# Optimization experiments

Measured on AMD Instinct MI355X. Metric: run time of the kernel, lower is better.

## Reference

```python
"""Hybrid chunk-causal streaming-encoder trunk: DEPTH post-norm (DeepNorm) residual layers.

Even layers: stick-breaking attention heads || multi-head latent attention heads (MLA, decoupled rotary key).
Odd layers : sliding-window grouped-query attention with sinks + ALiBi || forgetting attention (FoX) heads.
Each layer uses one combined input projection whose columns are split among all head groups, plus a
SiLU gate path of the full mixing width; gated head outputs are concatenated into one output projection.
x <- LayerNorm(alpha * x + mixer(x)).  16 learned meta tokens are prepended and dropped at the end.

Inputs : x (BATCH, SEQ, D_MODEL) float32 plus per-layer parameters (see setup_inputs).
Output : (BATCH, SEQ, D_MODEL).
"""
import jax, jax.numpy as jnp
from jax import lax

D_MODEL = 1024
BATCH = 8
SEQ = 4096
DEPTH = 4

CHUNK = 64
N_META = 16
Q_BLOCK = 128
HEAD_DIM = 64
SB_HEADS = 8
MLA_HEADS = 8
MLA_NOPE = 64
MLA_ROPE = 32
MLA_V = 64
MLA_Q_RANK = 256
MLA_KV_RANK = 256
ROPE_BASE = 10000.0
SWA_HEADS = 8
SWA_KV_HEADS = 2
WINDOW = 128
WINDOW_CHUNKS = WINDOW // CHUNK
BAND_BACK = WINDOW + CHUNK
FOX_HEADS = 8
FORGET_BIAS_INIT = 3.0

A_WIDTH = SB_HEADS * HEAD_DIM
B_WIDTH = MLA_HEADS * MLA_V
C_WIDTH = SWA_HEADS * HEAD_DIM
C_KV_WIDTH = SWA_KV_HEADS * HEAD_DIM
D_WIDTH = FOX_HEADS * HEAD_DIM
EVEN_WIDTH = A_WIDTH + B_WIDTH
ODD_WIDTH = C_WIDTH + D_WIDTH
EVEN_IN = 3 * A_WIDTH + MLA_Q_RANK + MLA_KV_RANK + MLA_ROPE + EVEN_WIDTH
ODD_IN = C_WIDTH + 2 * C_KV_WIDTH + 3 * D_WIDTH + FOX_HEADS + ODD_WIDTH
N_EVEN = (DEPTH + 1) // 2
N_ODD = DEPTH // 2

DN_ALPHA = (2 * DEPTH) ** 0.25
DN_BETA = (8 * DEPTH) ** -0.25
LN_EPS = 1e-5
RMS_EPS = 1e-6
NEG = -1e30


def _split(t, sizes):
    out, start = [], 0
    for w in sizes:
        out.append(t[..., start:start + w])
        start += w
    return out


def _layer_norm(x, g, b):
    xf = x.astype(jnp.float32)
    mu = jnp.mean(xf, -1, keepdims=True)
    var = jnp.mean(jnp.square(xf - mu), -1, keepdims=True)
    return ((xf - mu) * lax.rsqrt(var + LN_EPS) * g.astype(jnp.float32) + b.astype(jnp.float32)).astype(x.dtype)


def _rms_norm(x, g):
    xf = x.astype(jnp.float32)
    return (xf * lax.rsqrt(jnp.mean(xf * xf, -1, keepdims=True) + RMS_EPS) * g.astype(jnp.float32)).astype(x.dtype)


def _rope(x, pos):
    half = x.shape[-1] // 2
    inv = ROPE_BASE ** (-jnp.arange(half, dtype=jnp.float32) / half)
    ang = pos.astype(jnp.float32)[:, None] * inv[None, :]
    cos = jnp.cos(ang)[None, :, None, :]
    sin = jnp.sin(ang)[None, :, None, :]
    xf = x.astype(jnp.float32)
    x1, x2 = xf[..., :half], xf[..., half:]
    return jnp.concatenate([x1 * cos - x2 * sin, x2 * cos + x1 * sin], -1).astype(x.dtype)


def _chunk_index(pos):
    return jnp.where(pos < N_META, 0, 1 + (pos - N_META) // CHUNK)


def _alibi_slopes(n):
    return jnp.asarray([2.0 ** (-8.0 * (h + 1) / n) for h in range(n)], dtype=jnp.float32)


def _stick_breaking(q, k, v):
    n = q.shape[1]
    scale = HEAD_DIM ** -0.5
    outs = []
    for q0 in range(0, n, Q_BLOCK):
        q1 = q0 + Q_BLOCK
        z = jnp.einsum('bqhd,bkhd->bhqk', q[:, q0:q1], k[:, :q1]).astype(jnp.float32) * scale
        past = jnp.arange(q1)[None, :] < jnp.arange(q0, q1)[:, None]
        log_stay = jnp.where(past, jax.nn.log_sigmoid(-z), 0.0)
        log_after = lax.cumsum(log_stay, axis=3, reverse=True) - log_stay
        w = jnp.where(past, jnp.exp(jax.nn.log_sigmoid(z) + log_after), 0.0)
        outs.append(jnp.einsum('bhqk,bkhd->bqhd', w.astype(v.dtype), v[:, :q1]))
    return jnp.concatenate(outs, axis=1)


def _mla(q_nope, q_rope, k_nope, k_rope, v, chunk):
    n = q_nope.shape[1]
    scale = (MLA_NOPE + MLA_ROPE) ** -0.5
    outs = []
    for q0 in range(0, n, Q_BLOCK):
        q1 = q0 + Q_BLOCK
        k1 = min(n, q1 + CHUNK)
        s = (jnp.einsum('bqhd,bkhd->bhqk', q_nope[:, q0:q1], k_nope[:, :k1])
             + jnp.einsum('bqhr,bkr->bhqk', q_rope[:, q0:q1], k_rope[:, :k1])).astype(jnp.float32) * scale
        vis = chunk[None, :k1] <= chunk[q0:q1, None]
        p = jax.nn.softmax(jnp.where(vis, s, NEG), axis=-1)
        outs.append(jnp.einsum('bhqk,bkhd->bqhd', p.astype(v.dtype), v[:, :k1]))
    return jnp.concatenate(outs, axis=1)


def _swa_sinks(q, k, v, sinks, chunk):
    b, n, hq, d = q.shape
    group = SWA_HEADS // SWA_KV_HEADS
    qg = q.reshape(b, n, SWA_KV_HEADS, group, d)
    slopes = _alibi_slopes(SWA_HEADS).reshape(SWA_KV_HEADS, group)
    sink = sinks.astype(jnp.float32).reshape(SWA_KV_HEADS, group)
    scale = HEAD_DIM ** -0.5
    outs = []
    for q0 in range(0, n, Q_BLOCK):
        q1 = q0 + Q_BLOCK
        k0 = max(N_META, q0 - BAND_BACK)
        k1 = min(n, q1 + CHUNK)
        kidx = jnp.concatenate([jnp.arange(N_META), jnp.arange(k0, k1)])
        kk = jnp.concatenate([k[:, :N_META], k[:, k0:k1]], axis=1)
        vv = jnp.concatenate([v[:, :N_META], v[:, k0:k1]], axis=1)
        tq = jnp.arange(q0, q1)
        dist = jnp.abs(tq[:, None] - kidx[None, :]).astype(jnp.float32)
        s = (jnp.einsum('bqgnd,bkgd->bgnqk', qg[:, q0:q1], kk).astype(jnp.float32) * scale
             - slopes[:, :, None, None] * dist)
        ct = chunk[q0:q1][:, None]
        cs = chunk[kidx][None, :]
        vis = (cs <= ct) & ((ct - cs <= WINDOW_CHUNKS) | (kidx[None, :] < N_META))
        s = jnp.where(vis, s, NEG)
        sink_col = jnp.broadcast_to(sink[None, :, :, None, None], s.shape[:-1] + (1,))
        p = jax.nn.softmax(jnp.concatenate([s, sink_col], axis=-1), axis=-1)[..., :-1]
        o = jnp.einsum('bgnqk,bkgd->bqgnd', p.astype(v.dtype), vv)
        outs.append(o.reshape(b, q1 - q0, hq, d))
    return jnp.concatenate(outs, axis=1)


def _forgetting(q, k, v, log_f):
    n = q.shape[1]
    scale = HEAD_DIM ** -0.5
    cum = jnp.cumsum(log_f, axis=1).transpose(0, 2, 1)
    outs = []
    for q0 in range(0, n, Q_BLOCK):
        q1 = q0 + Q_BLOCK
        s = (jnp.einsum('bqhd,bkhd->bhqk', q[:, q0:q1], k[:, :q1]).astype(jnp.float32) * scale
             + cum[:, :, q0:q1, None] - cum[:, :, None, :q1])
        vis = jnp.arange(q1)[None, :] <= jnp.arange(q0, q1)[:, None]
        p = jax.nn.softmax(jnp.where(vis, s, NEG), axis=-1)
        outs.append(jnp.einsum('bhqk,bkhd->bqhd', p.astype(v.dtype), v[:, :q1]))
    return jnp.concatenate(outs, axis=1)


def _even_mixer(h, w_in, g_cq, g_ckv, w_uq, w_ukv, w_out, chunk):
    b, n, _ = h.shape
    proj = h @ w_in
    qa, ka, va, cq, ckv, kr, gate = _split(
        proj, [A_WIDTH, A_WIDTH, A_WIDTH, MLA_Q_RANK, MLA_KV_RANK, MLA_ROPE, EVEN_WIDTH])
    heads = lambda t, nh: t.reshape(b, n, nh, -1)
    o_a = _stick_breaking(heads(qa, SB_HEADS), heads(ka, SB_HEADS), heads(va, SB_HEADS))
    pos = jnp.arange(n)
    q = (_rms_norm(cq, g_cq) @ w_uq).reshape(b, n, MLA_HEADS, MLA_NOPE + MLA_ROPE)
    kv = (_rms_norm(ckv, g_ckv) @ w_ukv).reshape(b, n, MLA_HEADS, MLA_NOPE + MLA_V)
    q_rope = _rope(q[..., MLA_NOPE:], pos)
    k_rope = _rope(kr[:, :, None, :], pos)[:, :, 0]
    o_b = _mla(q[..., :MLA_NOPE], q_rope, kv[..., :MLA_NOPE], k_rope, kv[..., MLA_NOPE:], chunk)
    mixed = jnp.concatenate([o_a.reshape(b, n, A_WIDTH), o_b.reshape(b, n, B_WIDTH)], axis=-1)
    return (mixed * jax.nn.silu(gate)) @ w_out


def _odd_mixer(h, w_in, b_forget, sinks, w_out, chunk):
    b, n, _ = h.shape
    proj = h @ w_in
    qc, kc, vc, qd, kd, vd, fz, gate = _split(
        proj, [C_WIDTH, C_KV_WIDTH, C_KV_WIDTH, D_WIDTH, D_WIDTH, D_WIDTH, FOX_HEADS, ODD_WIDTH])
    heads = lambda t, nh: t.reshape(b, n, nh, -1)
    o_c = _swa_sinks(heads(qc, SWA_HEADS), heads(kc, SWA_KV_HEADS), heads(vc, SWA_KV_HEADS), sinks, chunk)
    log_f = jax.nn.log_sigmoid(fz.astype(jnp.float32) + b_forget.astype(jnp.float32))
    o_d = _forgetting(heads(qd, FOX_HEADS), heads(kd, FOX_HEADS), heads(vd, FOX_HEADS), log_f)
    mixed = jnp.concatenate([o_c.reshape(b, n, C_WIDTH), o_d.reshape(b, n, D_WIDTH)], axis=-1)
    return (mixed * jax.nn.silu(gate)) @ w_out


def setup_inputs(seed: int = 0) -> dict:
    key = jax.random.key(seed)
    ks = jax.random.split(key, 15)
    nrm = lambda k, shape, scale: jax.random.normal(k, shape, jnp.float32) * scale
    return {
        'x': nrm(ks[0], (BATCH, SEQ, D_MODEL), 1.0),
        'meta_tokens': nrm(ks[1], (N_META, D_MODEL), 1.0),
        'w_in_even': nrm(ks[2], (N_EVEN, D_MODEL, EVEN_IN), D_MODEL ** -0.5),
        'g_cq': 1.0 + nrm(ks[3], (N_EVEN, MLA_Q_RANK), 0.02),
        'g_ckv': 1.0 + nrm(ks[4], (N_EVEN, MLA_KV_RANK), 0.02),
        'w_uq': nrm(ks[5], (N_EVEN, MLA_Q_RANK, MLA_HEADS * (MLA_NOPE + MLA_ROPE)), MLA_Q_RANK ** -0.5),
        'w_ukv': nrm(ks[6], (N_EVEN, MLA_KV_RANK, MLA_HEADS * (MLA_NOPE + MLA_V)), MLA_KV_RANK ** -0.5),
        'w_out_even': nrm(ks[7], (N_EVEN, EVEN_WIDTH, D_MODEL), DN_BETA * EVEN_WIDTH ** -0.5),
        'w_in_odd': nrm(ks[8], (N_ODD, D_MODEL, ODD_IN), D_MODEL ** -0.5),
        'b_forget': FORGET_BIAS_INIT + nrm(ks[9], (N_ODD, FOX_HEADS), 0.1),
        'sink_logits': nrm(ks[10], (N_ODD, SWA_HEADS), 0.5),
        'w_out_odd': nrm(ks[11], (N_ODD, ODD_WIDTH, D_MODEL), DN_BETA * ODD_WIDTH ** -0.5),
        'ln_gain': 1.0 + nrm(ks[12], (DEPTH, D_MODEL), 0.02),
        'ln_bias': nrm(ks[13], (DEPTH, D_MODEL), 0.02),
    }


def reference(x, meta_tokens, w_in_even, g_cq, g_ckv, w_uq, w_ukv, w_out_even,
              w_in_odd, b_forget, sink_logits, w_out_odd, ln_gain, ln_bias):
    b, s, d = x.shape
    n = s + N_META
    n_pad = -(-n // Q_BLOCK) * Q_BLOCK
    h = jnp.concatenate([jnp.broadcast_to(meta_tokens[None].astype(x.dtype), (b, N_META, d)), x,
                         jnp.zeros((b, n_pad - n, d), x.dtype)], axis=1)
    chunk = _chunk_index(jnp.arange(n_pad))
    for layer in range(DEPTH):
        i = layer // 2
        if layer % 2 == 0:
            y = _even_mixer(h, w_in_even[i], g_cq[i], g_ckv[i], w_uq[i], w_ukv[i], w_out_even[i], chunk)
        else:
            y = _odd_mixer(h, w_in_odd[i], b_forget[i], sink_logits[i], w_out_odd[i], chunk)
        h = _layer_norm(DN_ALPHA * h + y, ln_gain[layer], ln_bias[layer])
    return h[:, N_META:N_META + s]
```

## Files before the change

kernel.hip:

```cpp
#include <hip/hip_runtime.h>
#include <hip/hip_cooperative_groups.h>
#include <cstdio>
#include <cstdint>
namespace cg = cooperative_groups;

#define LAS __attribute__((address_space(3)))
typedef unsigned short bf16_t;
typedef short bf16x8 __attribute__((ext_vector_type(8)));
typedef short s16x4 __attribute__((ext_vector_type(4)));
typedef float f32x4 __attribute__((ext_vector_type(4)));
typedef float f32x16 __attribute__((ext_vector_type(16)));
typedef unsigned u32x2 __attribute__((ext_vector_type(2)));
typedef unsigned u32x4 __attribute__((ext_vector_type(4)));

constexpr int DM = 1024, NB = 8, SEQ = 4096, NMETA = 16;
constexpr int POFF = 48;
constexpr int LPAD = 4160;
constexpr int T = NB * LPAD;
constexpr int NMT = T / 256;
constexpr int NIN = 3328;
constexpr int SRC_EVEN_IN = 3104, SRC_ODD_IN = 3336;
constexpr int NUNIT_SEQ = LPAD / 32;
constexpr float LOG2E = 1.4426950408889634f;
constexpr float DN_ALPHA = 1.681792830507429f;
constexpr float NEGB = -1e30f;

constexpr int E_GATE = 2048, E_KR = 3072, O_GATE = 2304;

constexpr size_t SZ_H = (size_t)T * DM * 4, SZ_HB = (size_t)T * DM * 2, SZ_PROJ = (size_t)T * NIN * 2, SZ_QM = (size_t)T * 768 * 2;
constexpr size_t OFF_H = 0, OFF_HB = OFF_H + SZ_H, OFF_PROJ = OFF_HB + SZ_HB, OFF_QM = OFF_PROJ + SZ_PROJ, OFF_W = OFF_QM + SZ_QM;
constexpr size_t SZ_WIN = (size_t)NIN * DM * 2, SZ_WUQ = 768 * 256 * 2, SZ_WUKV = 1024 * 256 * 2, SZ_WOUT = (size_t)DM * DM * 2;
constexpr size_t OFF_WINE = OFF_W, OFF_WUQ = OFF_WINE + 2 * SZ_WIN, OFF_WUKV = OFF_WUQ + 2 * SZ_WUQ, OFF_WOUTE = OFF_WUKV + 2 * SZ_WUKV,
                 OFF_WINO = OFF_WOUTE + 2 * SZ_WOUT, OFF_WOUTO = OFF_WINO + 2 * SZ_WIN, OFF_SSQ = OFF_WOUTO + 2 * SZ_WOUT;
constexpr size_t SZ_SSQ = (size_t)4 * T * 4;
constexpr size_t OFF_LCUM = OFF_SSQ + SZ_SSQ, SZ_LCUM = (size_t)NB * 8 * LPAD * 4;
constexpr size_t OFF_UTOT = OFF_LCUM + SZ_LCUM, SZ_UTOT = (size_t)NB * 8 * 256 * 4;
constexpr size_t OFF_ROPE = OFF_UTOT + SZ_UTOT, SZ_ROPE = (size_t)LPAD * 16 * 8;
constexpr size_t WS_END = OFF_ROPE + SZ_ROPE;

struct Params {
    const float *x, *meta, *w_in_even, *g_cq, *g_ckv, *w_uq, *w_ukv, *w_out_even, *w_in_odd, *b_forget, *sinks, *w_out_odd, *ln_gain, *ln_bias;
    float* out; unsigned char* ws;
};

__device__ __forceinline__ unsigned cvtpk(float lo, float hi) { unsigned r; asm volatile("v_cvt_pk_bf16_f32 %0, %1, %2" : "=v"(r) : "v"(lo), "v"(hi)); return r; }
__device__ __forceinline__ float shx(float v, int mask, int lane) { return __int_as_float(__builtin_amdgcn_ds_bpermute((lane ^ mask) << 2, __float_as_int(v))); }
__device__ __forceinline__ int crow(int r, int hi) { return (r & 3) + 8 * (r >> 2) + 4 * hi; }
__device__ __forceinline__ float silu_f(float x) { return x / (1.f + __expf(-x)); }
__device__ __forceinline__ void store4bf(bf16_t* p, f32x4 v) { u32x2 w; w.x = cvtpk(v[0], v[1]); w.y = cvtpk(v[2], v[3]); *(u32x2*)p = w; }

constexpr int HTB = 128 * 64 * 2;
__device__ __forceinline__ int lds_byte(int r, int c) { const int st = (r >> 4) * 2 + (c >> 5), rr = r & 15, cc = c & 31, ob = rr * 64 + cc * 2; return st * 1024 + (ob ^ (((ob >> 9) & 1) << 5)); }
__device__ __forceinline__ void stage_rc(int b, int& R, int& C) { const int st = b / 1024, sb = b % 1024, swz = sb ^ (((sb >> 9) & 1) << 5); R = (st >> 1) * 16 + swz / 64; C = (st & 1) * 32 + (swz % 64) / 2; }

enum { TR_NONE = 0, TR_SCALE, TR_SILU, TR_SSQ, TR_ROPEKR, TR_UPQ, TR_UPKV, TR_OUT };
struct Epi { int tr; float fac; bf16_t* dst; int ldd; float* aux; const float2* rope; };

struct TileOrder {
    int nM, nN, nwg;
    __device__ __forceinline__ void init(int nM_, int nN_) { nM = nM_; nN = nN_; nwg = nM * nN; }
    __device__ __forceinline__ bool get(int L, int& pm, int& pn) const {
        if (L >= nwg) return false;
        int wgid = L; { const int q = nwg / 8, r = nwg % 8, xcd = wgid % 8, off = wgid / 8; wgid = (xcd < r ? xcd * (q + 1) : r * (q + 1) + (xcd - r) * q) + off; }
        const int nig = 8 * nN, gid = wgid / nig, fm = gid * 8, gsz = (nM - fm) < 8 ? (nM - fm) : 8;
// ... 5 lines not shown
#define G_SB(b, h) ((4 + (b) * 2 + (h)) * HTB)
#define G_STAGE(bufoff, gbase, voff, qstep) do { _Pragma("unroll") for (int _i = 0; _i < 2; ++_i) \
    __builtin_amdgcn_global_load_lds((const unsigned*)((const char*)(gbase) + (size_t)_i * (qstep) + (voff)), (LAS unsigned*)(lds + (bufoff) + ldsw + _i * 8192), 16, 0, 0); } while (0)
#define G_STA(b, h, kt) G_STAGE(G_SA(b, h), Ab + (size_t)(h) * hstepA + (size_t)(kt) * 128, voffA, qstepA)
#define G_STB(b, h, kt) G_STAGE(G_SB(b, h), Bb + (size_t)(h) * hstepB + (size_t)(kt) * 128, voffB, qstepB)
#define G_LDA(dst, b, h) do { _Pragma("unroll") for (int m = 0; m < 4; ++m) _Pragma("unroll") for (int k = 0; k < 2; ++k) dst[m][k] = *(const LAS bf16x8*)(lds + G_SA(b, h) + aoff + m * 2048 + k * 1024); } while (0)
#define G_LDB(dst, b, h) do { _Pragma("unroll") for (int n = 0; n < 2; ++n) _Pragma("unroll") for (int k = 0; k < 2; ++k) dst[n][k] = *(const LAS bf16x8*)(lds + G_SB(b, h) + boff + n * 2048 + k * 1024); } while (0)
#define G_MMA(ai, bj, At, Bt) do { __builtin_amdgcn_s_setprio(1); _Pragma("unroll") for (int m = 0; m < 4; ++m) _Pragma("unroll") for (int n = 0; n < 2; ++n) _Pragma("unroll") for (int k = 0; k < 2; ++k) \
    acc[ai][bj][m][n] = __builtin_amdgcn_mfma_f32_16x16x32_bf16(Bt[n][k], At[m][k], acc[ai][bj][m][n], 0, 0, 0); __builtin_amdgcn_s_setprio(0); } while (0)
#define WAIT_V(n) asm volatile("s_waitcnt vmcnt(" #n ")" ::: "memory")
#define WAIT_L(n) asm volatile("s_waitcnt lgkmcnt(" #n ")" ::: "memory")
#define BAR __builtin_amdgcn_s_barrier()
#define SCHED __builtin_amdgcn_sched_barrier(0)

enum { GK_IN_EVEN = 0, GK_IN_ODD, GK_UPQ, GK_UPKV, GK_OUT_EVEN, GK_OUT_ODD };
__device__ __forceinline__ void gemm_unit(LAS unsigned char* lds, unsigned char* ws, int kind_, int li_, int pm_, int pn_) {
    asm volatile("" : "+s"(ws));
    const int kind = __builtin_amdgcn_readfirstlane(kind_), li = __builtin_amdgcn_readfirstlane(li_), pm = __builtin_amdgcn_readfirstlane(pm_), pn = __builtin_amdgcn_readfirstlane(pn_);
    int tid = threadIdx.x; asm volatile("" : "+v"(tid));
    const int wid = __builtin_amdgcn_readfirstlane(tid >> 6), lane = tid & 63, wr = wid >> 2, wc = wid & 3, fr = lane & 15, fq = lane >> 4;
    const bf16_t* A; const bf16_t* Bt; int lda, ldb, K;
    {
        const bf16_t* proj = (const bf16_t*)(ws + OFF_PROJ);
        if (kind == GK_IN_EVEN)       { A = (const bf16_t*)(ws + OFF_HB); lda = DM; Bt = (const bf16_t*)(ws + OFF_WINE + li * SZ_WIN); ldb = DM; K = DM; }
        else if (kind == GK_IN_ODD)   { A = (const bf16_t*)(ws + OFF_HB); lda = DM; Bt = (const bf16_t*)(ws + OFF_WINO + li * SZ_WIN); ldb = DM; K = DM; }
        else if (kind == GK_UPQ)      { A = proj + 1536; lda = NIN; Bt = (const bf16_t*)(ws + OFF_WUQ + li * SZ_WUQ); ldb = 256; K = 256; }
        else if (kind == GK_UPKV)     { A = proj + 1792; lda = NIN; Bt = (const bf16_t*)(ws + OFF_WUKV + li * SZ_WUKV); ldb = 256; K = 256; }
        else if (kind == GK_OUT_EVEN) { A = proj + E_GATE; lda = NIN; Bt = (const bf16_t*)(ws + OFF_WOUTE + li * SZ_WOUT); ldb = DM; K = DM; }
        else                          { A = proj + O_GATE; lda = NIN; Bt = (const bf16_t*)(ws + OFF_WOUTO + li * SZ_WOUT); ldb = DM; K = DM; }
    }
    unsigned voffA, voffB;
// ... 68 lines not shown
#pragma unroll
    for (int ai = 0; ai < 2; ++ai)
#pragma unroll
        for (int m = 0; m < 4; ++m) {
            const int row = pm * 256 + ai * 128 + e_wr * 64 + m * 16 + e_fr;
            float rs = ep.fac, ss = 0.f;
            if (tr == TR_UPQ || tr == TR_UPKV) rs = ep.fac / sqrtf(ep.aux[row] * (1.0f / 256.0f) + 1e-6f);
            const int pp = row % LPAD;
#pragma unroll
            for (int bj = 0; bj < 2; ++bj)
#pragma unroll
                for (int n = 0; n < 2; ++n) {
                    const int col = pn * 256 + bj * 128 + e_wc * 32 + n * 16 + 4 * e_fq;
                    f32x4 v = acc[ai][bj][m][n];
                    if (tr == TR_OUT) {
                        float* hp = ep.aux + (size_t)row * DM + col; const f32x4 hv = *(const f32x4*)hp;
                        *(f32x4*)hp = hv * DN_ALPHA + v;
                    } else {
                        if (tr == TR_SCALE || tr == TR_UPKV) v = v * rs;
                        else if (tr == TR_SILU) { v[0] = silu_f(v[0]); v[1] = silu_f(v[1]); v[2] = silu_f(v[2]); v[3] = silu_f(v[3]); }
                        else if (tr == TR_SSQ) ss += v[0] * v[0] + v[1] * v[1] + v[2] * v[2] + v[3] * v[3];
                        else if (tr == TR_ROPEKR) {
                            const int rc = col - E_KR;
                            if (rc < 32) { const float2 c0 = ep.rope[pp * 16 + (rc >> 1)], c1 = ep.rope[pp * 16 + (rc >> 1) + 1];
                                const float a0 = v[0] * c0.x - v[1] * c0.y, b0 = v[1] * c0.x + v[0] * c0.y, a1 = v[2] * c1.x - v[3] * c1.y, b1 = v[3] * c1.x + v[2] * c1.y;
                                v = (f32x4){a0, b0, a1, b1}; }
                        } else if (tr == TR_UPQ) {
                            v = v * rs; const int rc = (col % 96) - 64;
                            if (rc >= 0) { const float2 c0 = ep.rope[pp * 16 + (rc >> 1)], c1 = ep.rope[pp * 16 + (rc >> 1) + 1];
                                const float a0 = v[0] * c0.x - v[1] * c0.y, b0 = v[1] * c0.x + v[0] * c0.y, a1 = v[2] * c1.x - v[3] * c1.y, b1 = v[3] * c1.x + v[2] * c1.y;
                                v = (f32x4){a0, b0, a1, b1}; }
                        }
                        if (!(tr == TR_ROPEKR && col >= E_KR + 32)) store4bf(ep.dst + (size_t)row * ep.ldd + col, v);
                    }
                }
            if (tr == TR_SSQ) { ss += shx(ss, 16, e_lane); ss += shx(ss, 32, e_lane); if (e_fq == 0) atomicAdd(ep.aux + row, ss); }
            SCHED;
        }
}

enum { M_SB = 0, M_MLA = 1, M_SWA = 2, M_FOX = 3 };
constexpr int ATT_FLAGS = 2 * (12288 + 8192);
constexpr int ATT_UTMP = ATT_FLAGS + 64;
constexpr int ATT_UOFF = ATT_UTMP + 544;
constexpr int ATT_CB = ATT_UOFF + 544 + 384;
#define MFMA32(a, b, c) __builtin_amdgcn_mfma_f32_32x32x16_bf16(a, b, c, 0, 0, 0)
__device__ __forceinline__ s16x4 vtr(const LAS unsigned char* p) { return __builtin_bit_cast(s16x4, __builtin_amdgcn_ds_read_tr16_b64_v4i16((LAS s16x4*)p)); }

template <int MODE>
__device__ __forceinline__ void attn_unit(const Params& P, LAS unsigned char* lds, int li, int b, int h, int qt) {
    constexpr int DK = (MODE == M_MLA) ? 96 : 64, NKS = DK / 16, KBYTES = (DK / 8) * 1024, BUFB = KBYTES + 8192;
    int tid = threadIdx.x; asm volatile("" : "+v"(tid));
    const int lane = tid & 63, r32 = lane & 31, hi = lane >> 5;
    const int wid = __builtin_amdgcn_readfirstlane(tid >> 6);
    unsigned char* wsa = P.ws; asm volatile("" : "+s"(wsa));
    bf16_t* proj = (bf16_t*)(wsa + OFF_PROJ);
    const bf16_t* qm = (const bf16_t*)(wsa + OFF_QM);
    const bf16_t* kvb = (const bf16_t*)(wsa + OFF_HB);
    const size_t rowbase = (size_t)b * LPAD;
    const int q0 = qt * 256, qw0 = q0 + wid * 32, cw = qw0 >> 6, qi = qw0 + r32;
    const bool wave_on = qw0 < LPAD;
    const int jmax = (q0 + 255) / 64 < 64 ? (q0 + 255) / 64 : 64;
    int nband = jmax + 1, ntiles = jmax + 1;
    if (MODE == M_SWA) { const int jlo = (4 * qt - 2) > 1 ? (4 * qt - 2) : 1; nband = jmax - jlo + 1; ntiles = nband + 1; }
    const bf16_t *Qp, *Kp, *Vp, *K2p = nullptr; int ldq, ldk, ldv; bf16_t* Op;
// ... 177 lines not shown
        }
    }
    __syncthreads();
    if (wave_on) {
        float inv = 1.f;
        if (MODE != M_SB) { float lt = lrow + shx(lrow, 32, lane); if (MODE == M_SWA) lt += __builtin_amdgcn_exp2f(sink2 - mrow); inv = 1.f / lt; }
        bf16_t* orow = Op + (rowbase + qi) * NIN;
#pragma unroll
        for (int db = 0; db < 2; ++db)
#pragma unroll
            for (int g = 0; g < 4; ++g) {
                bf16_t* p = orow + 32 * db + 8 * g + 4 * hi;
                const u32x2 gw = *(const u32x2*)p;
                const float g0 = __uint_as_float(gw.x << 16), g1 = __uint_as_float(gw.x & 0xffff0000u), g2 = __uint_as_float(gw.y << 16), g3 = __uint_as_float(gw.y & 0xffff0000u);
                f32x4 v = (f32x4){o[db][4 * g + 0] * inv * g0, o[db][4 * g + 1] * inv * g1, o[db][4 * g + 2] * inv * g2, o[db][4 * g + 3] * inv * g3};
                store4bf(p, v);
            }
    }
#undef TILE_OF
#undef GLOAD
#undef LWRITE
}

template <class CM>
__device__ __forceinline__ void convert_T(LAS unsigned char* lds, const float* src, int lds_src, bf16_t* dst, int K, int Nd, const float* kscale, CM cm) {
    LAS float* tile = (LAS float*)lds;
    const int tid = threadIdx.x, tk = K / 64, tn = Nd / 64;
    for (int t = blockIdx.x; t < tk * tn; t += gridDim.x) {
        const int k0 = (t % tk) * 64, n0 = (t / tk) * 64;
#pragma unroll
        for (int i = 0; i < 8; ++i) {
// ... 14 lines not shown
struct CmEvenIn { __device__ __forceinline__ int operator()(int n) const { if (n < 2048) return n; if (n < 3072) return n + 32; if (n < 3104) { const int rc = n - 3072; return 2048 + (rc >> 1) + 16 * (rc & 1); } return -1; } };
struct CmOddIn { __device__ __forceinline__ int operator()(int n) const { return n < 2304 ? n : n + 8; } };
struct CmUq { __device__ __forceinline__ int operator()(int n) const { const int hh = n / 96, c = n % 96; if (c < 64) return n; const int rc = c - 64; return hh * 96 + 64 + (rc >> 1) + 16 * (rc & 1); } };

__device__ __forceinline__ void prep_phase(const Params& P, LAS unsigned char* lds) {
    unsigned char* ws = P.ws;
    for (int i = 0; i < 2; ++i) {
        convert_T(lds, P.w_in_even + (size_t)i * DM * SRC_EVEN_IN, SRC_EVEN_IN, (bf16_t*)(ws + OFF_WINE + i * SZ_WIN), DM, NIN, nullptr, CmEvenIn());
        convert_T(lds, P.w_in_odd + (size_t)i * DM * SRC_ODD_IN, SRC_ODD_IN, (bf16_t*)(ws + OFF_WINO + i * SZ_WIN), DM, NIN, nullptr, CmOddIn());
        convert_T(lds, P.w_out_even + (size_t)i * DM * DM, DM, (bf16_t*)(ws + OFF_WOUTE + i * SZ_WOUT), DM, DM, nullptr, CmIdent());
        convert_T(lds, P.w_out_odd + (size_t)i * DM * DM, DM, (bf16_t*)(ws + OFF_WOUTO + i * SZ_WOUT), DM, DM, nullptr, CmIdent());
        convert_T(lds, P.w_uq + (size_t)i * 256 * 768, 768, (bf16_t*)(ws + OFF_WUQ + i * SZ_WUQ), 256, 768, P.g_cq + i * 256, CmUq());
        convert_T(lds, P.w_ukv + (size_t)i * 256 * 1024, 1024, (bf16_t*)(ws + OFF_WUKV + i * SZ_WUKV), 256, 1024, P.g_ckv + i * 256, CmIdent());
    }
    const size_t gtid = (size_t)blockIdx.x * 512 + threadIdx.x, gn = (size_t)gridDim.x * 512;
    float* H = (float*)(ws + OFF_H); bf16_t* HB = (bf16_t*)(ws + OFF_HB);
    for (size_t idx = gtid; idx < (size_t)T * 256; idx += gn) {
        const int row = (int)(idx >> 8), c4 = (int)(idx & 255), b = row / LPAD, pp = row % LPAD;
        f32x4 v = (f32x4){0.f, 0.f, 0.f, 0.f};
        if (pp >= 64) v = *(const f32x4*)(P.x + ((size_t)(b * SEQ + pp - 64)) * DM + c4 * 4);
        else if (pp >= POFF) v = *(const f32x4*)(P.meta + (size_t)(pp - POFF) * DM + c4 * 4);
        *(f32x4*)(H + (size_t)row * DM + c4 * 4) = v;
        store4bf(HB + (size_t)row * DM + c4 * 4, v);
    }
    float2* rope = (float2*)(ws + OFF_ROPE);
    for (size_t idx = gtid; idx < (size_t)LPAD * 16; idx += gn) {
        const int pp = (int)(idx >> 4), i = (int)(idx & 15); const int pos = pp >= POFF ? pp - POFF : 0;
        const float inv = powf(10000.0f, -(float)i / 16.0f); const float ang = (float)pos * inv;
        float sn, cs; sincosf(ang, &sn, &cs); rope[idx] = make_float2(cs, sn);
    }
    float* ssq = (float*)(ws + OFF_SSQ);
    for (size_t idx = gtid; idx < (size_t)4 * T; idx += gn) ssq[idx] = 0.f;
}

__device__ __forceinline__ void ln_phase(const Params& P, LAS unsigned char* lds, int layer, bool fz, int fi, bool last) {
    int tid = threadIdx.x; asm volatile("" : "+v"(tid));
    const int lane = tid & 63, wid = tid >> 6;
    unsigned char* ws = P.ws; asm volatile("" : "+s"(ws));
    float* H = (float*)(ws + OFF_H); bf16_t* HB = (bf16_t*)(ws + OFF_HB);
    LAS float* wfz = (LAS float*)lds;
    LAS float* lc = (LAS float*)(lds + 32768);
    LAS float* wt = (LAS float*)(lds + 32768 + 1024);
    if (fz) {
        const float* src = P.w_in_odd + (size_t)fi * DM * SRC_ODD_IN + 2304;
        for (int e = tid; e < 8192; e += 512) wfz[e] = src[(size_t)(e >> 3) * SRC_ODD_IN + (e & 7)];
        __syncthreads();
    }
    const float* gain = P.ln_gain + layer * DM; const float* bias = P.ln_bias + layer * DM;
    f32x4 gv[4], bv[4];
#pragma unroll
    for (int i = 0; i < 4; ++i) { gv[i] = *(const f32x4*)(gain + 4 * lane + 256 * i); bv[i] = *(const f32x4*)(bias + 4 * lane + 256 * i); }
    float bfg[8];
#pragma unroll
    for (int hd = 0; hd < 8; ++hd) bfg[hd] = fz ? P.b_forget[fi * 8 + hd] : 0.f;
    for (int unit = blockIdx.x; unit < T / 32; unit += gridDim.x) {
        float run[8];
#pragma unroll
        for (int hd = 0; hd < 8; ++hd) run[hd] = 0.f;
        for (int rr = 0; rr < 4; ++rr) {
            const int row = unit * 32 + wid * 4 + rr, b = row / LPAD, pp = row % LPAD;
            float* hp = H + (size_t)row * DM;
            f32x4 v[4]; float s = 0.f;
#pragma unroll
            for (int i = 0; i < 4; ++i) { v[i] = *(const f32x4*)(hp + 4 * lane + 256 * i); s += (v[i][0] + v[i][1]) + (v[i][2] + v[i][3]); }
#pragma unroll
            for (int o = 1; o < 64; o <<= 1) s += shx(s, o, lane);
            const float mu = s * (1.0f / 1024.0f); float q = 0.f;
#pragma unroll
            for (int i = 0; i < 4; ++i) { v[i] = v[i] - mu; q += (v[i][0] * v[i][0] + v[i][1] * v[i][1]) + (v[i][2] * v[i][2] + v[i][3] * v[i][3]); }
#pragma unroll
            for (int o = 1; o < 64; o <<= 1) q += shx(q, o, lane);
            const float rstd = 1.0f / sqrtf(q * (1.0f / 1024.0f) + 1e-5f);
#pragma unroll
            for (int i = 0; i < 4; ++i) v[i] = v[i] * rstd * gv[i] + bv[i];
            if (last) {
                if (pp >= 64) { float* op = P.out + ((size_t)(b * SEQ + pp - 64)) * DM;
#pragma unroll
                    for (int i = 0; i < 4; ++i) *(f32x4*)(op + 4 * lane + 256 * i) = v[i]; }
            } else {
#pragma unroll
                for (int i = 0; i < 4; ++i) { *(f32x4*)(hp + 4 * lane + 256 * i) = v[i]; store4bf(HB + (size_t)row * DM + 4 * lane + 256 * i, v[i]); }
            }
            if (fz) {
                float d[8];
#pragma unroll
                for (int hd = 0; hd < 8; ++hd) d[hd] = 0.f;
#pragma unroll
                for (int i = 0; i < 4; ++i)
#pragma unroll
                    for (int e = 0; e < 4; ++e) {
                        const LAS float* wp = wfz + (4 * lane + 256 * i + e) * 8; const f32x4 w0 = *(const LAS f32x4*)wp, w1 = *(const LAS f32x4*)(wp + 4);
                        const float y = v[i][e];
                        d[0] += y * w0[0]; d[1] += y * w0[1]; d[2] += y * w0[2]; d[3] += y * w0[3]; d[4] += y * w1[0]; d[5] += y * w1[1]; d[6] += y * w1[2]; d[7] += y * w1[3];
                    }
#pragma unroll
                for (int hd = 0; hd < 8; ++hd) {
                    float a = d[hd];
#pragma unroll
                    for (int o = 1; o < 64; o <<= 1) a += shx(a, o, lane);
                    const float xx = a + bfg[hd];
                    const float lf = fminf(xx, 0.f) - log1pf(expf(-fabsf(xx)));
                    run[hd] += lf;
                    if (lane == 0) lc[(wid * 4 + rr) * 8 + hd] = run[hd];
                }
            }
        }
        if (fz) {
            if (lane == 0) {
#pragma unroll
                for (int hd = 0; hd < 8; ++hd) wt[wid * 8 + hd] = run[hd];
            }
            __syncthreads();
            const int b = (unit * 32) / LPAD, pp0 = (unit * 32) % LPAD;
            if (tid < 256) {
                const int r = tid >> 3, hd = tid & 7, w = r >> 2; float off = 0.f;
                for (int w2 = 0; w2 < w; ++w2) off += wt[w2 * 8 + hd];
                ((float*)(ws + OFF_LCUM))[(size_t)(b * 8 + hd) * LPAD + pp0 + r] = lc[r * 8 + hd] + off;
            }
            if (tid < 8) { float tt = 0.f; for (int w2 = 0; w2 < 8; ++w2) tt += wt[w2 * 8 + tid]; ((float*)(ws + OFF_UTOT))[(size_t)(b * 8 + tid) * 256 + (pp0 >> 5)] = tt; }
            __syncthreads();
        }
    }
}

__global__ void __launch_bounds__(512) fwd_megakernel(Params P) {
    extern __shared__ __attribute__((aligned(16))) unsigned char lds_raw[];
    LAS unsigned char* lds = (LAS unsigned char*)lds_raw;
    cg::grid_group grid = cg::this_grid();
    unsigned char* ws = P.ws;
    const int G = gridDim.x, bid = blockIdx.x;
    bf16_t* proj = (bf16_t*)(ws + OFF_PROJ);
    const float2* rope = (const float2*)(ws + OFF_ROPE);

#ifndef NO_PREP
    prep_phase(P, lds);
#endif
    grid.sync();

    for (int layer = 0; layer < 4; ++layer) {
        const int li = layer >> 1; const bool even = (layer & 1) == 0;
        {
            TileOrder ord; ord.init(NMT, 13);
            for (int i = 0;; ++i) {
                int pm, pn; if (!ord.get(i * G + bid, pm, pn)) break;
#ifndef NO_GEMM
                gemm_unit(lds, ws, even ? GK_IN_EVEN : GK_IN_ODD, li, pm, pn);
#endif
            }
        }
        grid.sync();
        if (even) {
            for (int u = bid; u < NMT * 7; u += G) {
                int kind, pm, pn;
                if (u < NMT * 3) { kind = GK_UPQ; pm = u / 3; pn = u % 3; } else { const int u2 = u - NMT * 3; kind = GK_UPKV; pm = u2 / 4; pn = u2 % 4; }
#ifndef NO_GEMM
                gemm_unit(lds, ws, kind, li, pm, pn);
#endif
            }
            grid.sync();
        }
        for (int r = 0; r * G < 2176; ++r) {
            const int s = r * G + ((r & 1) ? (G - 1 - bid) : bid);
            if (s >= 2176) continue;
            const bool heavy = s < 1088; const int idx = heavy ? s : s - 1088;
            const int qt = 16 - idx / 64, bh = idx % 64, b = bh >> 3, h = bh & 7;
#ifndef NO_ATTN
            if (even) { if (heavy) attn_unit<M_MLA>(P, lds, li, b, h, qt); else attn_unit<M_SB>(P, lds, li, b, h, qt); }
            else      { if (heavy) attn_unit<M_FOX>(P, lds, li, b, h, qt); else attn_unit<M_SWA>(P, lds, li, b, h, qt); }
#endif
        }
        grid.sync();
        {
            TileOrder ord; ord.init(NMT, 4);
            for (int i = 0;; ++i) { int pm, pn; if (!ord.get(i * G + bid, pm, pn)) break;
#ifndef NO_GEMM
                gemm_unit(lds, ws, even ? GK_OUT_EVEN : GK_OUT_ODD, li, pm, pn);
#endif
            }
        }
        grid.sync();
#ifndef NO_LN
        ln_phase(P, lds, layer,  even,  li,  layer == 3);
#endif
        if (layer < 3) grid.sync();
    }
}

extern "C" void kernel_launch(void* const* d_in, const int* in_sizes, int n_in, void* d_out, int out_size, void* d_ws, size_t ws_size, hipStream_t stream) {
    constexpr size_t kDynLds = 131072;
    static int grid_blocks = 0;
    if (!grid_blocks) {
        int dev = 0, cus = 0, per_cu = 0;
        hipGetDevice(&dev);
        hipDeviceGetAttribute(&cus, hipDeviceAttributeMultiprocessorCount, dev);
        hipFuncSetAttribute((const void*)fwd_megakernel, hipFuncAttributeMaxDynamicSharedMemorySize, (int)kDynLds);
        hipOccupancyMaxActiveBlocksPerMultiprocessor(&per_cu, (const void*)fwd_megakernel, 512, kDynLds);
        if (per_cu < 1) per_cu = 1;
        if (per_cu > 1) per_cu = 1;
        grid_blocks = cus * per_cu;
        if (ws_size < WS_END) fprintf(stderr, "kernel_launch: workspace too small: %zu < %zu\n", ws_size, (size_t)WS_END);
    }
    Params p{};
    p.x = (const float*)d_in[0]; p.meta = (const float*)d_in[1]; p.w_in_even = (const float*)d_in[2]; p.g_cq = (const float*)d_in[3]; p.g_ckv = (const float*)d_in[4];
    p.w_uq = (const float*)d_in[5]; p.w_ukv = (const float*)d_in[6]; p.w_out_even = (const float*)d_in[7]; p.w_in_odd = (const float*)d_in[8]; p.b_forget = (const float*)d_in[9];
    p.sinks = (const float*)d_in[10]; p.w_out_odd = (const float*)d_in[11]; p.ln_gain = (const float*)d_in[12]; p.ln_bias = (const float*)d_in[13];
    p.out = (float*)d_out; p.ws = (unsigned char*)d_ws;
    void* args[] = {&p};
    hipError_t e = hipLaunchCooperativeKernel((const void*)fwd_megakernel, dim3(grid_blocks), dim3(512), args, kDynLds, stream);
    if (e != hipSuccess) fprintf(stderr, "cooperative launch failed: %s (grid %d)\n", hipGetErrorString(e), grid_blocks);
}
```

Baseline: 4.470 ms.

## Use hierarchical XCD-aware grid barrier, fold residual init into out GEMM, batch LN rows

Replaces cooperative grid.sync between phases with a custom two-level atomic barrier that groups blocks by XCD before a top-level rendezvous. It also stops writing the fp32 residual buffer during prep, since layer 0's output GEMM now reads x/meta directly. The LayerNorm phase loads four rows at once with interleaved reductions and uses a butterfly transpose for the forget-gate head sums. REP_* repetition macros with dry-run flags are added for profiling. The custom barrier depends on hand-written atomics and a spin timeout that breaks out silently, which adds a correctness risk.

```diff
diff --git a/kernel.hip b/kernel.hip
--- a/kernel.hip
+++ b/kernel.hip
@@ -3,6 +3,18 @@
 #include <cstdio>
 #include <cstdint>
 namespace cg = cooperative_groups;
+#ifndef REP_GEMM
+#define REP_GEMM 1
+#endif
+#ifndef REP_ATTN
+#define REP_ATTN 1
+#endif
+#ifndef REP_LN
+#define REP_LN 1
+#endif
+#ifndef REP_PREP
+#define REP_PREP 1
+#endif
 
 #define LAS __attribute__((address_space(3)))
 typedef unsigned short bf16_t;
@@ -36,7 +48,8 @@
 constexpr size_t OFF_LCUM = OFF_SSQ + SZ_SSQ, SZ_LCUM = (size_t)NB * 8 * LPAD * 4;
 constexpr size_t OFF_UTOT = OFF_LCUM + SZ_LCUM, SZ_UTOT = (size_t)NB * 8 * 256 * 4;
 constexpr size_t OFF_ROPE = OFF_UTOT + SZ_UTOT, SZ_ROPE = (size_t)LPAD * 16 * 8;
-constexpr size_t WS_END = OFF_ROPE + SZ_ROPE;
+constexpr size_t OFF_BAR = OFF_ROPE + SZ_ROPE, SZ_BAR = 16384;
+constexpr size_t WS_END = OFF_BAR + SZ_BAR;
 
 struct Params {
     const float *x, *meta, *w_in_even, *g_cq, *g_ckv, *w_uq, *w_ukv, *w_out_even, *w_in_odd, *b_forget, *sinks, *w_out_odd, *ln_gain, *ln_bias;
@@ -48,6 +61,68 @@
 __device__ __forceinline__ int crow(int r, int hi) { return (r & 3) + 8 * (r >> 2) + 4 * hi; }
 __device__ __forceinline__ float silu_f(float x) { return x / (1.f + __expf(-x)); }
 __device__ __forceinline__ void store4bf(bf16_t* p, f32x4 v) { u32x2 w; w.x = cvtpk(v[0], v[1]); w.y = cvtpk(v[2], v[3]); *(u32x2*)p = w; }
+
+
+#define XB_TMO      128
+#define XB_XCNT(j)  (256  + 64 * (j))
+#define XB_XSUB(j)  (1280 + 64 * (j))
+#define XB_XGEN(j)  (2304 + 64 * (j))
+#define XB_TOP      3328
+#define XB_TOPGEN   3392
+#define XCD_BAR_WORDS 3456
+#define XB_SPIN_CAP (1u << 18)
+__device__ __forceinline__ unsigned xb_ld(unsigned* p)              { return __hip_atomic_load(p, __ATOMIC_RELAXED, __HIP_MEMORY_SCOPE_AGENT); }
+__device__ __forceinline__ unsigned xb_add(unsigned* p, unsigned v) { return __hip_atomic_fetch_add(p, v, __ATOMIC_RELAXED, __HIP_MEMORY_SCOPE_AGENT); }
+__device__ __forceinline__ unsigned xb_xcc_id() { return (unsigned)__builtin_amdgcn_s_getreg((3 << 11) | 20) & 0xFu; }
+#define XB_SPIN(cond, bar) do { unsigned _sp = 0; while (cond) { __builtin_amdgcn_s_sleep(1); \
+    if ((++_sp & 255u) == 0u) { if (xb_ld(&(bar)[XB_TMO])) break; if (_sp > XB_SPIN_CAP) { atomicAdd(&(bar)[XB_TMO], 1u); break; } } } } while (0)
+struct XcdBarrier { unsigned* bar; unsigned x; volatile LAS unsigned* st; };
+__device__ __forceinline__ XcdBarrier xcd_barrier_post(unsigned* bar, volatile LAS unsigned* st) {
+    XcdBarrier b; b.bar = bar; b.x = xb_xcc_id(); b.st = st;
+    if (threadIdx.x == 0) (void)xb_add(&bar[XB_XCNT(b.x)], 1u);
+    return b;
+}
+__device__ __forceinline__ void xcd_barrier_complete(unsigned* bar, unsigned x, unsigned& nloc, unsigned& nx) {
+    const unsigned G = gridDim.x * gridDim.y * gridDim.z;
+    unsigned sum, cnt, mine, sp = 0u;
+    for (;;) {
+        sum = 0u; cnt = 0u; mine = 0u;
+#pragma unroll
+        for (unsigned j = 0; j < 16; ++j) { const unsigned c = xb_ld(&bar[XB_XCNT(j)]); sum += c; cnt += (c > 0u) ? 1u : 0u; mine = (j == x) ? c : mine; }
+        if (sum == G) break;
+        __builtin_amdgcn_s_sleep(1);
+        if ((++sp & 255u) == 0u) { if (xb_ld(&bar[XB_TMO])) break; if (sp > XB_SPIN_CAP) { atomicAdd(&bar[XB_TMO], 1u); break; } }
+    }
+    nloc = mine > 0u ? mine : 1u; nx = cnt > 0u ? cnt : 1u;
+}
+__device__ __forceinline__ void xcd_barrier(const XcdBarrier& b) {
+    asm volatile("s_waitcnt vmcnt(0)" ::: "memory");
+    __syncthreads();
+    if (threadIdx.x == 0) {
+        unsigned* bar = b.bar;
+        __builtin_amdgcn_s_waitcnt(0);
+        unsigned nloc = b.st[0], nx = b.st[1];
+        if (nloc == 0u) { xcd_barrier_complete(bar, b.x, nloc, nx); b.st[0] = nloc; b.st[1] = nx; }
+        const unsigned old = xb_add(&bar[XB_XSUB(b.x)], 1u);
+        const unsigned gen = old / nloc;
+        if (old + 1u == (gen + 1u) * nloc) {
+            __builtin_amdgcn_fence(__ATOMIC_RELEASE, "agent");
+            asm volatile("s_waitcnt vmcnt(0)" ::: "memory");
+            const unsigned og = xb_add(&bar[XB_TOP], 1u);
+            const unsigned tg = og / nx;
+            if (og + 1u == (tg + 1u) * nx) xb_add(&bar[XB_TOPGEN], 1u);
+            else XB_SPIN(xb_ld(&bar[XB_TOPGEN]) == tg, bar);
+            __builtin_amdgcn_fence(__ATOMIC_ACQUIRE, "agent");
+            xb_add(&bar[XB_XGEN(b.x)], 1u);
+            asm volatile("s_waitcnt vmcnt(0)" ::: "memory");
+        } else {
+            XB_SPIN(xb_ld(&bar[XB_XGEN(b.x)]) == gen, bar);
+            __builtin_amdgcn_fence(__ATOMIC_ACQUIRE, "agent");
+            asm volatile("s_waitcnt vmcnt(0)" ::: "memory");
+        }
+    }
+    __syncthreads();
+}
 
 constexpr int HTB = 128 * 64 * 2;
 __device__ __forceinline__ int lds_byte(int r, int c) { const int st = (r >> 4) * 2 + (c >> 5), rr = r & 15, cc = c & 31, ob = rr * 64 + cc * 2; return st * 1024 + (ob ^ (((ob >> 9) & 1) << 5)); }
@@ -83,7 +158,7 @@
 #define SCHED __builtin_amdgcn_sched_barrier(0)
 
 enum { GK_IN_EVEN = 0, GK_IN_ODD, GK_UPQ, GK_UPKV, GK_OUT_EVEN, GK_OUT_ODD };
-__device__ __forceinline__ void gemm_unit(LAS unsigned char* lds, unsigned char* ws, int kind_, int li_, int pm_, int pn_) {
+__device__ __forceinline__ void gemm_unit(LAS unsigned char* lds, unsigned char* ws, int kind_, int li_, int pm_, int pn_, bool dry = false, const float* x0 = nullptr, const float* meta0 = nullptr) {
     asm volatile("" : "+s"(ws));
     const int kind = __builtin_amdgcn_readfirstlane(kind_), li = __builtin_amdgcn_readfirstlane(li_), pm = __builtin_amdgcn_readfirstlane(pm_), pn = __builtin_amdgcn_readfirstlane(pn_);
     int tid = threadIdx.x; asm volatile("" : "+v"(tid));
@@ -182,8 +257,13 @@
                     const int col = pn * 256 + bj * 128 + e_wc * 32 + n * 16 + 4 * e_fq;
                     f32x4 v = acc[ai][bj][m][n];
                     if (tr == TR_OUT) {
-                        float* hp = ep.aux + (size_t)row * DM + col; const f32x4 hv = *(const f32x4*)hp;
-                        *(f32x4*)hp = hv * DN_ALPHA + v;
+                        float* hp = ep.aux + (size_t)row * DM + col; f32x4 hv;
+                        if (x0) {
+                            hv = (f32x4){0.f, 0.f, 0.f, 0.f};
+                            if (pp >= 64) hv = *(const f32x4*)(x0 + ((size_t)((row / LPAD) * SEQ + pp - 64)) * DM + col);
+                            else if (pp >= POFF) hv = *(const f32x4*)(meta0 + (size_t)(pp - POFF) * DM + col);
+                        } else hv = *(const f32x4*)hp;
+                        if (!dry) *(f32x4*)hp = hv * DN_ALPHA + v;
                     } else {
                         if (tr == TR_SCALE || tr == TR_UPKV) v = v * rs;
                         else if (tr == TR_SILU) { v[0] = silu_f(v[0]); v[1] = silu_f(v[1]); v[2] = silu_f(v[2]); v[3] = silu_f(v[3]); }
@@ -202,7 +282,7 @@
                         if (!(tr == TR_ROPEKR && col >= E_KR + 32)) store4bf(ep.dst + (size_t)row * ep.ldd + col, v);
                     }
                 }
-            if (tr == TR_SSQ) { ss += shx(ss, 16, e_lane); ss += shx(ss, 32, e_lane); if (e_fq == 0) atomicAdd(ep.aux + row, ss); }
+            if (tr == TR_SSQ) { ss += shx(ss, 16, e_lane); ss += shx(ss, 32, e_lane); if (e_fq == 0 && !dry) atomicAdd(ep.aux + row, ss); }
             SCHED;
         }
 }
@@ -216,7 +296,7 @@
 __device__ __forceinline__ s16x4 vtr(const LAS unsigned char* p) { return __builtin_bit_cast(s16x4, __builtin_amdgcn_ds_read_tr16_b64_v4i16((LAS s16x4*)p)); }
 
 template <int MODE>
-__device__ __forceinline__ void attn_unit(const Params& P, LAS unsigned char* lds, int li, int b, int h, int qt) {
+__device__ __forceinline__ void attn_unit(const Params& P, LAS unsigned char* lds, int li, int b, int h, int qt, bool dry = false) {
     constexpr int DK = (MODE == M_MLA) ? 96 : 64, NKS = DK / 16, KBYTES = (DK / 8) * 1024, BUFB = KBYTES + 8192;
     int tid = threadIdx.x; asm volatile("" : "+v"(tid));
     const int lane = tid & 63, r32 = lane & 31, hi = lane >> 5;
@@ -424,7 +504,7 @@
                 const u32x2 gw = *(const u32x2*)p;
                 const float g0 = __uint_as_float(gw.x << 16), g1 = __uint_as_float(gw.x & 0xffff0000u), g2 = __uint_as_float(gw.y << 16), g3 = __uint_as_float(gw.y & 0xffff0000u);
                 f32x4 v = (f32x4){o[db][4 * g + 0] * inv * g0, o[db][4 * g + 1] * inv * g1, o[db][4 * g + 2] * inv * g2, o[db][4 * g + 3] * inv * g3};
-                store4bf(p, v);
+                if (!dry) store4bf(p, v);
             }
     }
 #undef TILE_OF
@@ -469,13 +549,13 @@
         convert_T(lds, P.w_ukv + (size_t)i * 256 * 1024, 1024, (bf16_t*)(ws + OFF_WUKV + i * SZ_WUKV), 256, 1024, P.g_ckv + i * 256, CmIdent());
     }
     const size_t gtid = (size_t)blockIdx.x * 512 + threadIdx.x, gn = (size_t)gridDim.x * 512;
-    float* H = (float*)(ws + OFF_H); bf16_t* HB = (bf16_t*)(ws + OFF_HB);
+    bf16_t* HB = (bf16_t*)(ws + OFF_HB);
+#pragma unroll 4
     for (size_t idx = gtid; idx < (size_t)T * 256; idx += gn) {
         const int row = (int)(idx >> 8), c4 = (int)(idx & 255), b = row / LPAD, pp = row % LPAD;
         f32x4 v = (f32x4){0.f, 0.f, 0.f, 0.f};
-        if (pp >= 64) v = *(const f32x4*)(P.x + ((size_t)(b * SEQ + pp - 64)) * DM + c4 * 4);
+        if (pp >= 64) v = __builtin_nontemporal_load((const f32x4*)(P.x + ((size_t)(b * SEQ + pp - 64)) * DM + c4 * 4));
         else if (pp >= POFF) v = *(const f32x4*)(P.meta + (size_t)(pp - POFF) * DM + c4 * 4);
-        *(f32x4*)(H + (size_t)row * DM + c4 * 4) = v;
         store4bf(HB + (size_t)row * DM + c4 * 4, v);
     }
     float2* rope = (float2*)(ws + OFF_ROPE);
@@ -488,7 +568,7 @@
     for (size_t idx = gtid; idx < (size_t)4 * T; idx += gn) ssq[idx] = 0.f;
 }
 
-__device__ __forceinline__ void ln_phase(const Params& P, LAS unsigned char* lds, int layer, bool fz, int fi, bool last) {
+__device__ __forceinline__ void ln_phase(const Params& P, LAS unsigned char* lds, int layer, bool fz, int fi, bool last, bool dry = false) {
     int tid = threadIdx.x; asm volatile("" : "+v"(tid));
     const int lane = tid & 63, wid = tid >> 6;
     unsigned char* ws = P.ws; asm volatile("" : "+s"(ws));
@@ -505,38 +585,52 @@
     f32x4 gv[4], bv[4];
 #pragma unroll
     for (int i = 0; i < 4; ++i) { gv[i] = *(const f32x4*)(gain + 4 * lane + 256 * i); bv[i] = *(const f32x4*)(bias + 4 * lane + 256 * i); }
-    float bfg[8];
-#pragma unroll
-    for (int hd = 0; hd < 8; ++hd) bfg[hd] = fz ? P.b_forget[fi * 8 + hd] : 0.f;
+    const int myhd = ((lane & 1) << 2) | (lane & 2) | ((lane >> 2) & 1);
+    const float bfg = fz ? P.b_forget[fi * 8 + myhd] : 0.f;
     for (int unit = blockIdx.x; unit < T / 32; unit += gridDim.x) {
-        float run[8];
-#pragma unroll
-        for (int hd = 0; hd < 8; ++hd) run[hd] = 0.f;
+        const int row0 = unit * 32 + wid * 4;
+        f32x4 v[4][4];
+#pragma unroll
+        for (int rr = 0; rr < 4; ++rr)
+#pragma unroll
+            for (int i = 0; i < 4; ++i) v[rr][i] = *(const f32x4*)(H + (size_t)(row0 + rr) * DM + 4 * lane + 256 * i);
+        float s[4], q[4];
+#pragma unroll
+        for (int rr = 0; rr < 4; ++rr) { s[rr] = 0.f;
+#pragma unroll
+            for (int i = 0; i < 4; ++i) s[rr] += (v[rr][i][0] + v[rr][i][1]) + (v[rr][i][2] + v[rr][i][3]); }
+#pragma unroll
+        for (int o = 1; o < 64; o <<= 1)
+#pragma unroll
+            for (int rr = 0; rr < 4; ++rr) s[rr] += shx(s[rr], o, lane);
+#pragma unroll
+        for (int rr = 0; rr < 4; ++rr) { const float mu = s[rr] * (1.0f / 1024.0f); q[rr] = 0.f;
+#pragma unroll
+            for (int i = 0; i < 4; ++i) { v[rr][i] = v[rr][i] - mu; q[rr] += (v[rr][i][0] * v[rr][i][0] + v[rr][i][1] * v[rr][i][1]) + (v[rr][i][2] * v[rr][i][2] + v[rr][i][3] * v[rr][i][3]); } }
+#pragma unroll
+        for (int o = 1; o < 64; o <<= 1)
+#pragma unroll
+            for (int rr = 0; rr < 4; ++rr) q[rr] += shx(q[rr], o, lane);
+#pragma unroll
         for (int rr = 0; rr < 4; ++rr) {
-            const int row = unit * 32 + wid * 4 + rr, b = row / LPAD, pp = row % LPAD;
-            float* hp = H + (size_t)row * DM;
-            f32x4 v[4]; float s = 0.f;
-#pragma unroll
-            for (int i = 0; i < 4; ++i) { v[i] = *(const f32x4*)(hp + 4 * lane + 256 * i); s += (v[i][0] + v[i][1]) + (v[i][2] + v[i][3]); }
-#pragma unroll
-            for (int o = 1; o < 64; o <<= 1) s += shx(s, o, lane);
-            const float mu = s * (1.0f / 1024.0f); float q = 0.f;
-#pragma unroll
-            for (int i = 0; i < 4; ++i) { v[i] = v[i] - mu; q += (v[i][0] * v[i][0] + v[i][1] * v[i][1]) + (v[i][2] * v[i][2] + v[i][3] * v[i][3]); }
-#pragma unroll
-            for (int o = 1; o < 64; o <<= 1) q += shx(q, o, lane);
-            const float rstd = 1.0f / sqrtf(q * (1.0f / 1024.0f) + 1e-5f);
-#pragma unroll
-            for (int i = 0; i < 4; ++i) v[i] = v[i] * rstd * gv[i] + bv[i];
-            if (last) {
+            const float rstd = 1.0f / sqrtf(q[rr] * (1.0f / 1024.0f) + 1e-5f);
+#pragma unroll
+            for (int i = 0; i < 4; ++i) v[rr][i] = v[rr][i] * rstd * gv[i] + bv[i];
+            const int row = row0 + rr, b = row / LPAD, pp = row % LPAD;
+            if (dry) { if (v[rr][0][0] == 123.456f) H[0] = 0.f; }
+            else if (last) {
                 if (pp >= 64) { float* op = P.out + ((size_t)(b * SEQ + pp - 64)) * DM;
 #pragma unroll
-                    for (int i = 0; i < 4; ++i) *(f32x4*)(op + 4 * lane + 256 * i) = v[i]; }
+                    for (int i = 0; i < 4; ++i) *(f32x4*)(op + 4 * lane + 256 * i) = v[rr][i]; }
             } else {
 #pragma unroll
-                for (int i = 0; i < 4; ++i) { *(f32x4*)(hp + 4 * lane + 256 * i) = v[i]; store4bf(HB + (size_t)row * DM + 4 * lane + 256 * i, v[i]); }
-            }
-            if (fz) {
+                for (int i = 0; i < 4; ++i) { *(f32x4*)(H + (size_t)row * DM + 4 * lane + 256 * i) = v[rr][i]; store4bf(HB + (size_t)row * DM + 4 * lane + 256 * i, v[rr][i]); }
+            }
+        }
+        if (fz) {
+            float run = 0.f;
+#pragma unroll
+            for (int rr = 0; rr < 4; ++rr) {
                 float d[8];
 #pragma unroll
                 for (int hd = 0; hd < 8; ++hd) d[hd] = 0.f;
@@ -545,34 +639,30 @@
 #pragma unroll
                     for (int e = 0; e < 4; ++e) {
                         const LAS float* wp = wfz + (4 * lane + 256 * i + e) * 8; const f32x4 w0 = *(const LAS f32x4*)wp, w1 = *(const LAS f32x4*)(wp + 4);
-                        const float y = v[i][e];
+                        const float y = v[rr][i][e];
                         d[0] += y * w0[0]; d[1] += y * w0[1]; d[2] += y * w0[2]; d[3] += y * w0[3]; d[4] += y * w1[0]; d[5] += y * w1[1]; d[6] += y * w1[2]; d[7] += y * w1[3];
                     }
-#pragma unroll
-                for (int hd = 0; hd < 8; ++hd) {
-                    float a = d[hd];
-#pragma unroll
-                    for (int o = 1; o < 64; o <<= 1) a += shx(a, o, lane);
-                    const float xx = a + bfg[hd];
-                    const float lf = fminf(xx, 0.f) - log1pf(expf(-fabsf(xx)));
-                    run[hd] += lf;
-                    if (lane == 0) lc[(wid * 4 + rr) * 8 + hd] = run[hd];
-                }
-            }
-        }
-        if (fz) {
-            if (lane == 0) {
-#pragma unroll
-                for (int hd = 0; hd < 8; ++hd) wt[wid * 8 + hd] = run[hd];
-            }
+                float e4[4], f2[2], g1;
+#pragma unroll
+                for (int k = 0; k < 4; ++k) { const float mine = (lane & 1) ? d[4 + k] : d[k], send = (lane & 1) ? d[k] : d[4 + k]; e4[k] = mine + shx(send, 1, lane); }
+#pragma unroll
+                for (int k = 0; k < 2; ++k) { const float mine = (lane & 2) ? e4[2 + k] : e4[k], send = (lane & 2) ? e4[k] : e4[2 + k]; f2[k] = mine + shx(send, 2, lane); }
+                { const float mine = (lane & 4) ? f2[1] : f2[0], send = (lane & 4) ? f2[0] : f2[1]; g1 = mine + shx(send, 4, lane); }
+                g1 += shx(g1, 8, lane); g1 += shx(g1, 16, lane); g1 += shx(g1, 32, lane);
+                const float xx = g1 + bfg;
+                const float lf = fminf(xx, 0.f) - log1pf(expf(-fabsf(xx)));
+                run += lf;
+                if (lane < 8) lc[(wid * 4 + rr) * 8 + myhd] = run;
+            }
+            if (lane < 8) wt[wid * 8 + myhd] = run;
             __syncthreads();
             const int b = (unit * 32) / LPAD, pp0 = (unit * 32) % LPAD;
-            if (tid < 256) {
+            if (tid < 256 && !dry) {
                 const int r = tid >> 3, hd = tid & 7, w = r >> 2; float off = 0.f;
                 for (int w2 = 0; w2 < w; ++w2) off += wt[w2 * 8 + hd];
                 ((float*)(ws + OFF_LCUM))[(size_t)(b * 8 + hd) * LPAD + pp0 + r] = lc[r * 8 + hd] + off;
             }
-            if (tid < 8) { float tt = 0.f; for (int w2 = 0; w2 < 8; ++w2) tt += wt[w2 * 8 + tid]; ((float*)(ws + OFF_UTOT))[(size_t)(b * 8 + tid) * 256 + (pp0 >> 5)] = tt; }
+            if (tid < 8 && !dry) { float tt = 0.f; for (int w2 = 0; w2 < 8; ++w2) tt += wt[w2 * 8 + tid]; ((float*)(ws + OFF_UTOT))[(size_t)(b * 8 + tid) * 256 + (pp0 >> 5)] = tt; }
             __syncthreads();
         }
     }
@@ -587,62 +677,65 @@
     bf16_t* proj = (bf16_t*)(ws + OFF_PROJ);
     const float2* rope = (const float2*)(ws + OFF_ROPE);
 
-#ifndef NO_PREP
-    prep_phase(P, lds);
-#endif
+    volatile LAS unsigned* xst = (volatile LAS unsigned*)(lds + 131072);
+    if (threadIdx.x == 0) { xst[0] = 0u; xst[1] = 0u; xst[2] = 0u; xst[3] = 0u; }
+    __syncthreads();
+    XcdBarrier xbar = xcd_barrier_post((unsigned*)(ws + OFF_BAR), xst);
+    for (int rep = 0; rep < REP_PREP; ++rep) { prep_phase(P, lds); if (rep + 1 < REP_PREP) grid.sync(); }
     grid.sync();
+#define GSYNC() xcd_barrier(xbar)
 
     for (int layer = 0; layer < 4; ++layer) {
         const int li = layer >> 1; const bool even = (layer & 1) == 0;
-        {
+        for (int rep = 0; rep < REP_GEMM; ++rep) {
             TileOrder ord; ord.init(NMT, 13);
             for (int i = 0;; ++i) {
                 int pm, pn; if (!ord.get(i * G + bid, pm, pn)) break;
-#ifndef NO_GEMM
-                gemm_unit(lds, ws, even ? GK_IN_EVEN : GK_IN_ODD, li, pm, pn);
-#endif
-            }
-        }
-        grid.sync();
+                gemm_unit(lds, ws, even ? GK_IN_EVEN : GK_IN_ODD, li, pm, pn, rep + 1 < REP_GEMM);
+            }
+            if (rep + 1 < REP_GEMM) GSYNC();
+        }
+        GSYNC();
         if (even) {
+            for (int rep = 0; rep < REP_GEMM; ++rep) {
             for (int u = bid; u < NMT * 7; u += G) {
                 int kind, pm, pn;
                 if (u < NMT * 3) { kind = GK_UPQ; pm = u / 3; pn = u % 3; } else { const int u2 = u - NMT * 3; kind = GK_UPKV; pm = u2 / 4; pn = u2 % 4; }
-#ifndef NO_GEMM
                 gemm_unit(lds, ws, kind, li, pm, pn);
-#endif
-            }
-            grid.sync();
-        }
+            }
+            if (rep + 1 < REP_GEMM) GSYNC();
+            }
+            GSYNC();
+        }
+        for (int rep = 0; rep < REP_ATTN; ++rep) {
+        const bool dry = rep + 1 < REP_ATTN;
         for (int r = 0; r * G < 2176; ++r) {
             const int s = r * G + ((r & 1) ? (G - 1 - bid) : bid);
             if (s >= 2176) continue;
             const bool heavy = s < 1088; const int idx = heavy ? s : s - 1088;
             const int qt = 16 - idx / 64, bh = idx % 64, b = bh >> 3, h = bh & 7;
-#ifndef NO_ATTN
-            if (even) { if (heavy) attn_unit<M_MLA>(P, lds, li, b, h, qt); else attn_unit<M_SB>(P, lds, li, b, h, qt); }
-            else      { if (heavy) attn_unit<M_FOX>(P, lds, li, b, h, qt); else attn_unit<M_SWA>(P, lds, li, b, h, qt); }
-#endif
-        }
-        grid.sync();
-        {
+            if (even) { if (heavy) attn_unit<M_MLA>(P, lds, li, b, h, qt, dry); else attn_unit<M_SB>(P, lds, li, b, h, qt, dry); }
+            else      { if (heavy) attn_unit<M_FOX>(P, lds, li, b, h, qt, dry); else attn_unit<M_SWA>(P, lds, li, b, h, qt, dry); }
+        }
+        GSYNC();
+        }
+        for (int rep = 0; rep < REP_GEMM; ++rep) {
             TileOrder ord; ord.init(NMT, 4);
             for (int i = 0;; ++i) { int pm, pn; if (!ord.get(i * G + bid, pm, pn)) break;
-#ifndef NO_GEMM
-                gemm_unit(lds, ws, even ? GK_OUT_EVEN : GK_OUT_ODD, li, pm, pn);
-#endif
-            }
-        }
-        grid.sync();
-#ifndef NO_LN
-        ln_phase(P, lds, layer,  even,  li,  layer == 3);
-#endif
-        if (layer < 3) grid.sync();
+                gemm_unit(lds, ws, even ? GK_OUT_EVEN : GK_OUT_ODD, li, pm, pn, rep + 1 < REP_GEMM, layer == 0 ? P.x : nullptr, layer == 0 ? P.meta : nullptr);
+            }
+            GSYNC();
+        }
+        for (int rep = 0; rep < REP_LN; ++rep) {
+            ln_phase(P, lds, layer,  even,  li,  layer == 3, rep + 1 < REP_LN);
+            if (rep + 1 < REP_LN) GSYNC();
+        }
+        if (layer < 3) GSYNC();
     }
 }
 
 extern "C" void kernel_launch(void* const* d_in, const int* in_sizes, int n_in, void* d_out, int out_size, void* d_ws, size_t ws_size, hipStream_t stream) {
-    constexpr size_t kDynLds = 131072;
+    constexpr size_t kDynLds = 131072 + 16;
     static int grid_blocks = 0;
     if (!grid_blocks) {
         int dev = 0, cus = 0, per_cu = 0;
@@ -660,6 +753,7 @@
     p.w_uq = (const float*)d_in[5]; p.w_ukv = (const float*)d_in[6]; p.w_out_even = (const float*)d_in[7]; p.w_in_odd = (const float*)d_in[8]; p.b_forget = (const float*)d_in[9];
     p.sinks = (const float*)d_in[10]; p.w_out_odd = (const float*)d_in[11]; p.ln_gain = (const float*)d_in[12]; p.ln_bias = (const float*)d_in[13];
     p.out = (float*)d_out; p.ws = (unsigned char*)d_ws;
+    (void)hipMemsetAsync((unsigned char*)d_ws + OFF_BAR, 0, SZ_BAR, stream);
     void* args[] = {&p};
     hipError_t e = hipLaunchCooperativeKernel((const void*)fwd_megakernel, dim3(grid_blocks), dim3(512), args, kDynLds, stream);
     if (e != hipSuccess) fprintf(stderr, "cooperative launch failed: %s (grid %d)\n", hipGetErrorString(e), grid_blocks);
```

Result: faster. 4.105 ms (-8.2%).
